# Performance work log

Hardware: AMD Instinct MI355X
Metric: run time of the kernel (lower is better)

The kernel has to match this reference:

```python
"""Hybrid decoder trunk with parallel head groups (Hymba-style integration).

Each layer: RMSNorm -> one combined input projection whose columns are split among
three causal token mixers (S5 diagonal state space, chunked gMLP spatial gating,
multi-scale trailing mean pooling), each widened with a SiLU gate path of its own width
-> concatenation over head groups -> one output projection -> residual add.
A final RMSNorm follows the last layer.

Inputs : x (BATCH, SEQ, D_MODEL) float32 plus per-layer parameters stacked on a leading DEPTH axis.
Output : (BATCH, SEQ, D_MODEL)
"""
import math
import jax, jax.numpy as jnp
from jax import lax
import numpy as np

D_MODEL = 2048
BATCH = 4
SEQ = 8192
DEPTH = 2

MIX_WIDTH = D_MODEL
S5_WIDTH = MIX_WIDTH // 4
SGU_WIDTH = MIX_WIDTH // 2
POOL_WIDTH = MIX_WIDTH - S5_WIDTH - SGU_WIDTH
S5_GROUP_CH = 16
S5_GROUPS = S5_WIDTH // S5_GROUP_CH
S5_STATE = 64
DT_MIN = 0.001
DT_MAX = 0.1
CHUNK = 128
SGU_HEAD_DIM = 128
SGU_HEADS = SGU_WIDTH // SGU_HEAD_DIM
POOL_WINDOWS = (2, 4, 8, 16)
POOL_GROUPS = len(POOL_WINDOWS)
POOL_GROUP_CH = POOL_WIDTH // POOL_GROUPS
SPLIT_SIZES = (S5_WIDTH, SGU_WIDTH, SGU_WIDTH, POOL_WIDTH, S5_WIDTH, SGU_WIDTH, POOL_WIDTH)
IN_COLS = sum(SPLIT_SIZES)
SPLIT_POINTS = tuple(int(s) for s in np.cumsum(SPLIT_SIZES)[:-1])
RMS_EPS = 1e-6
LN_EPS = 1e-5


def rms_norm(x, g):
    xf = x.astype(jnp.float32)
    y = xf * lax.rsqrt(jnp.mean(xf * xf, axis=-1, keepdims=True) + RMS_EPS)
    return (y * g.astype(jnp.float32)).astype(x.dtype)


def s5_mixer(xa, lam_re, lam_im, b_re, b_im, c_re, c_im, d_skip, log_dt, w_glu, b_glu):
    bsz, seq, _ = xa.shape
    f32 = jnp.float32
    xg = xa.astype(f32).reshape(bsz, seq, S5_GROUPS, S5_GROUP_CH)
    lam = lax.complex(lam_re.astype(f32), lam_im.astype(f32))
    dt = jnp.exp(log_dt.astype(f32))[:, None]
    lam_bar = jnp.exp(lam * dt)
    b = lax.complex(b_re.astype(f32), b_im.astype(f32))
    b_bar = ((lam_bar - 1.0) / lam)[..., None] * b
    c = lax.complex(c_re.astype(f32), c_im.astype(f32))
    bu = jnp.einsum('blgh,gph->blgp', xg.astype(jnp.complex64), b_bar)
    a = jnp.broadcast_to(lam_bar, (1, seq) + lam_bar.shape)

    def combine(left, right):
        a_l, b_l = left
        a_r, b_r = right
        return a_r * a_l, a_r * b_l + b_r

    _, states = lax.associative_scan(combine, (a, bu), axis=1)
    y = jnp.einsum('blgp,ghp->blgh', states, c).real + d_skip.astype(f32) * xg
    y = jax.nn.gelu(y.reshape(bsz, seq, S5_WIDTH)).astype(xa.dtype)
    return y * jax.nn.sigmoid(y @ w_glu + b_glu)


def sgu_mixer(u, v, ln_g, ln_b, w_s, b_s):
    bsz, seq, _ = v.shape
    u = jax.nn.gelu(u)
    vf = jax.nn.gelu(v).astype(jnp.float32)
    mu = jnp.mean(vf, axis=-1, keepdims=True)
    var = jnp.mean(jnp.square(vf - mu), axis=-1, keepdims=True)
    vn = ((vf - mu) * lax.rsqrt(var + LN_EPS) * ln_g.astype(jnp.float32)
          + ln_b.astype(jnp.float32)).astype(v.dtype)
    vn = vn.reshape(bsz, seq // CHUNK, CHUNK, SGU_HEADS, SGU_HEAD_DIM)
    causal = jnp.tril(jnp.ones((CHUNK, CHUNK), dtype=bool))
    ws = jnp.where(causal[None], w_s, jnp.zeros_like(w_s))
    s = jnp.einsum('hts,bcshd->bcthd', ws, vn) + jnp.transpose(b_s)[:, :, None]
    return u * s.reshape(bsz, seq, SGU_WIDTH)


def pool_mixer(xc, w_pool, pool_scale):
    bsz, seq, _ = xc.shape
    xg = xc.astype(jnp.float32).reshape(bsz, seq, POOL_GROUPS, POOL_GROUP_CH)
    cs = jnp.cumsum(xg, axis=1)
    pos = jnp.arange(1, seq + 1, dtype=jnp.float32)[None, :, None]
    outs = []
    for g, w in enumerate(POOL_WINDOWS):
        c = cs[:, :, g]
        lagged = jnp.pad(c[:, :seq - w], ((0, 0), (w, 0), (0, 0)))
        mean = (c - lagged) / jnp.minimum(pos, float(w))
        outs.append(mean - xg[:, :, g])
    p = jnp.stack(outs, axis=2).astype(xc.dtype)
    y = jnp.einsum('blgc,gcd->blgd', p, w_pool).reshape(bsz, seq, POOL_WIDTH)
    return y * pool_scale


def setup_inputs(seed: int = 0) -> dict:
    key = jax.random.key(seed)
    ks = jax.random.split(key, 24)
    f32 = jnp.float32
    nrm = lambda k, shape: jax.random.normal(k, shape, dtype=f32)
    L, D = DEPTH, D_MODEL
    G, P, H = S5_GROUPS, S5_STATE, S5_GROUP_CH
    x = nrm(ks[0], (BATCH, SEQ, D))
    norm_g = 1.0 + 0.02 * nrm(ks[1], (L, D))
    w_in = nrm(ks[2], (L, D, IN_COLS)) * D ** -0.5
    lam_re = -0.5 + 0.01 * nrm(ks[3], (L, G, P))
    lam_im = math.pi * jnp.arange(P, dtype=f32)[None, None, :] + 0.01 * nrm(ks[4], (L, G, P))
    b_re = nrm(ks[5], (L, G, P, H)) * (2.0 * H) ** -0.5
    b_im = nrm(ks[6], (L, G, P, H)) * (2.0 * H) ** -0.5
    c_re = nrm(ks[7], (L, G, H, P)) * P ** -0.5
    c_im = nrm(ks[8], (L, G, H, P)) * P ** -0.5
    d_skip = nrm(ks[9], (L, G, H))
    log_dt = jax.random.uniform(ks[10], (L, G), dtype=f32,
                                minval=math.log(DT_MIN), maxval=math.log(DT_MAX))
    w_glu = nrm(ks[11], (L, S5_WIDTH, S5_WIDTH)) * S5_WIDTH ** -0.5
    b_glu = 0.01 * nrm(ks[12], (L, S5_WIDTH))
    ln_g = 1.0 + 0.02 * nrm(ks[13], (L, SGU_WIDTH))
    ln_b = 0.02 * nrm(ks[14], (L, SGU_WIDTH))
    w_s = nrm(ks[15], (L, SGU_HEADS, CHUNK, CHUNK)) * CHUNK ** -0.5
    b_s = 1.0 + 0.02 * nrm(ks[16], (L, SGU_HEADS, CHUNK))
    w_pool = nrm(ks[17], (L, POOL_GROUPS, POOL_GROUP_CH, POOL_GROUP_CH)) * POOL_GROUP_CH ** -0.5
    pool_scale = 1.0 + 0.1 * nrm(ks[18], (L, POOL_WIDTH))
    w_out = nrm(ks[19], (L, MIX_WIDTH, D)) * MIX_WIDTH ** -0.5
    final_g = 1.0 + 0.02 * nrm(ks[20], (D,))
    return {'x': x, 'norm_g': norm_g, 'w_in': w_in, 'lam_re': lam_re, 'lam_im': lam_im,
            'b_re': b_re, 'b_im': b_im, 'c_re': c_re, 'c_im': c_im, 'd_skip': d_skip,
            'log_dt': log_dt, 'w_glu': w_glu, 'b_glu': b_glu, 'ln_g': ln_g, 'ln_b': ln_b,
            'w_s': w_s, 'b_s': b_s, 'w_pool': w_pool, 'pool_scale': pool_scale,
            'w_out': w_out, 'final_g': final_g}


def reference(x, norm_g, w_in, lam_re, lam_im, b_re, b_im, c_re, c_im, d_skip, log_dt,
              w_glu, b_glu, ln_g, ln_b, w_s, b_s, w_pool, pool_scale, w_out, final_g):
    for i in range(DEPTH):
        h = rms_norm(x, norm_g[i])
        z = h @ w_in[i]
        xa, u, v, xc, ga, gb, gc = jnp.split(z, SPLIT_POINTS, axis=-1)
        ya = s5_mixer(xa, lam_re[i], lam_im[i], b_re[i], b_im[i], c_re[i], c_im[i],
                      d_skip[i], log_dt[i], w_glu[i], b_glu[i]) * jax.nn.silu(ga)
        yb = sgu_mixer(u, v, ln_g[i], ln_b[i], w_s[i], b_s[i]) * jax.nn.silu(gb)
        yc = pool_mixer(xc, w_pool[i], pool_scale[i]) * jax.nn.silu(gc)
        y = jnp.concatenate([ya.astype(x.dtype), yb.astype(x.dtype), yc.astype(x.dtype)], axis=-1)
        x = x + y @ w_out[i]
    return rms_norm(x, final_g)
```

## Files before the change

kernel.hip:

```cpp
#include <hip/hip_runtime.h>
#include <cstdio>
#include <cstdint>

#ifndef MK_MULTI
#define MK_MULTI 0
#endif

#define LAS __attribute__((address_space(3)))
#define GAS __attribute__((address_space(1)))
typedef unsigned short bf16_t;
typedef short bf16x8 __attribute__((ext_vector_type(8)));
typedef float f32x4 __attribute__((ext_vector_type(4)));
typedef float f32x2 __attribute__((ext_vector_type(2)));
typedef unsigned u32x4 __attribute__((ext_vector_type(4)));
typedef unsigned u32x2 __attribute__((ext_vector_type(2)));
typedef unsigned long long u64;

constexpr int DM = 2048, NB = 4, SEQ = 8192, DEPTH = 2, MTOK = NB * SEQ;
constexpr int S5W = 512, SGUW = 1024, POOLW = 512, INC = 5120;
constexpr int S5G = 32, S5H = 16, S5P = 64;
constexpr int NSEG = MTOK / 16, SEGB = SEQ / 16; constexpr int WA_ROWS = 3584, WB_ROWS = 1536;
constexpr float RMS_EPS = 1e-6f, LN_EPS = 1e-5f;
constexpr float SSQ_SCALE = 16777216.0f;

// ... 250 lines not shown
                    w.z = cvt_pk_bf16(gelu_f(a1[0]) * silu_f(g1[0]), gelu_f(a1[1]) * silu_f(g1[1])); w.w = cvt_pk_bf16(gelu_f(a1[2]) * silu_f(g1[2]), gelu_f(a1[3]) * silu_f(g1[3]));
                    *(u32x4*)((bf16_t*)(ws + WS_UG) + (size_t)row * 1024 + u.cb + cw) = w; }
            return;
        }
        bf16_t* base = (bf16_t*)(ws + (type == 2 ? WS_XC : WS_SG)); const int ld = type == 3 ? 1024 : 512;
#pragma unroll
        for (int ai = 0; ai < 2; ++ai)
#pragma unroll
            for (int m = 0; m < 4; ++m) { const int row = row0 + ai * 128 + m * 16; const float rs = rstd_of(row); bf16_t* rowp = base + (size_t)row * ld + u.cb + cw;
#pragma unroll
                for (int bj = 0; bj < 2; ++bj) { f32x4 v0 = acc[ai][bj][m][0] * rs, v1 = acc[ai][bj][m][1] * rs;
                    if (type == 3) {
#pragma unroll
                        for (int e = 0; e < 4; ++e) { v0[e] = silu_f(v0[e]); v1[e] = silu_f(v1[e]); } }
                    u32x4 w; w.x = cvt_pk_bf16(v0[0], v0[1]); w.y = cvt_pk_bf16(v0[2], v0[3]); w.z = cvt_pk_bf16(v1[0], v1[1]); w.w = cvt_pk_bf16(v1[2], v1[3]);
                    *(u32x4*)(rowp + bj * 128) = w; } }
    }
};
struct EpiMix {
    unsigned char* ws; int l;
    __device__ __forceinline__ void operator()(const f32x4 (&acc)[2][2][4][2], const Unit& u, int wr, int wc, int fr, int fq) const {
        const int row0 = u.pm * 256 + wr * 64 + fr, cw = u.cb + wc * 32 + 8 * fq;
        const bf16_t* YG = (const bf16_t*)(ws + WS_YG); const bf16_t* SG = (const bf16_t*)(ws + WS_SG); bf16_t* Y = (bf16_t*)(ws + WS_Y);
        const float* bglu = (const float*)(ws + WS_PAR) + PAR_BGLU + l * S5W; const float* pscale = (const float*)(ws + WS_PAR) + PAR_PSC + l * POOLW;
        f32x4 cv[2][2];
#pragma unroll
        for (int bj = 0; bj < 2; ++bj)
#pragma unroll
            for (int n = 0; n < 2; ++n) cv[bj][n] = *(const f32x4*)((u.type == 0 ? bglu : pscale) + cw + bj * 128 + 4 * n);
#pragma unroll
        for (int ai = 0; ai < 2; ++ai)
#pragma unroll
            for (int m = 0; m < 4; ++m) { const int row = row0 + ai * 128 + m * 16;
#pragma unroll
                for (int bj = 0; bj < 2; ++bj) { const int col = cw + bj * 128; const f32x4 a0 = acc[ai][bj][m][0], a1 = acc[ai][bj][m][1]; float o[8];
                    if (u.type == 0) {
                        const u32x4 yg = *(const u32x4*)(YG + (size_t)row * 512 + col), sg = *(const u32x4*)(SG + (size_t)row * 1024 + col);
                        o[0] = bf_lo(yg.x) * sigmoid_f(a0[0] + cv[bj][0][0]) * bf_lo(sg.x); o[1] = bf_hi(yg.x) * sigmoid_f(a0[1] + cv[bj][0][1]) * bf_hi(sg.x);
                        o[2] = bf_lo(yg.y) * sigmoid_f(a0[2] + cv[bj][0][2]) * bf_lo(sg.y); o[3] = bf_hi(yg.y) * sigmoid_f(a0[3] + cv[bj][0][3]) * bf_hi(sg.y);
                        o[4] = bf_lo(yg.z) * sigmoid_f(a1[0] + cv[bj][1][0]) * bf_lo(sg.z); o[5] = bf_hi(yg.z) * sigmoid_f(a1[1] + cv[bj][1][1]) * bf_hi(sg.z);
                        o[6] = bf_lo(yg.w) * sigmoid_f(a1[2] + cv[bj][1][2]) * bf_lo(sg.w); o[7] = bf_hi(yg.w) * sigmoid_f(a1[3] + cv[bj][1][3]) * bf_hi(sg.w);
                        u32x4 w; w.x = cvt_pk_bf16(o[0], o[1]); w.y = cvt_pk_bf16(o[2], o[3]); w.z = cvt_pk_bf16(o[4], o[5]); w.w = cvt_pk_bf16(o[6], o[7]);
                        *(u32x4*)(Y + (size_t)row * DM + col) = w;
                    } else {
                        const u32x4 sg = *(const u32x4*)(SG + (size_t)row * 1024 + 512 + col);
                        o[0] = a0[0] * cv[bj][0][0] * bf_lo(sg.x); o[1] = a0[1] * cv[bj][0][1] * bf_hi(sg.x); o[2] = a0[2] * cv[bj][0][2] * bf_lo(sg.y); o[3] = a0[3] * cv[bj][0][3] * bf_hi(sg.y);
                        o[4] = a1[0] * cv[bj][1][0] * bf_lo(sg.z); o[5] = a1[1] * cv[bj][1][1] * bf_hi(sg.z); o[6] = a1[2] * cv[bj][1][2] * bf_lo(sg.w); o[7] = a1[3] * cv[bj][1][3] * bf_hi(sg.w);
                        u32x4 w; w.x = cvt_pk_bf16(o[0], o[1]); w.y = cvt_pk_bf16(o[2], o[3]); w.z = cvt_pk_bf16(o[4], o[5]); w.w = cvt_pk_bf16(o[6], o[7]);
                        *(u32x4*)(Y + (size_t)row * DM + 1536 + col) = w;
                    } } }
    }
};
struct EpiOut {
    const float* base; float* out; unsigned char* ws; int l; int do_ssq;
    __device__ __forceinline__ void operator()(const f32x4 (&acc)[2][2][4][2], const Unit& u, int wr, int wc, int fr, int fq) const {
        const int row0 = u.pm * 256 + wr * 64 + fr, cw = u.cb + wc * 32 + 8 * fq;
        bf16_t* XB = (bf16_t*)(ws + WS_XB); u64* ssq_next = (u64*)(ws + WS_SSQ) + (size_t)(l + 1) * MTOK;
#pragma unroll
        for (int ai = 0; ai < 2; ++ai)
#pragma unroll
            for (int m = 0; m < 4; ++m) { const int row = row0 + ai * 128 + m * 16; float s = 0.f;
#pragma unroll
                for (int bj = 0; bj < 2; ++bj) { const size_t off = (size_t)row * DM + cw + bj * 128;
                    const f32x4 v0 = *(const f32x4*)(base + off) + acc[ai][bj][m][0], v1 = *(const f32x4*)(base + off + 4) + acc[ai][bj][m][1];
                    *(f32x4*)(out + off) = v0; *(f32x4*)(out + off + 4) = v1;
                    u32x4 w; w.x = cvt_pk_bf16(v0[0], v0[1]); w.y = cvt_pk_bf16(v0[2], v0[3]); w.z = cvt_pk_bf16(v1[0], v1[1]); w.w = cvt_pk_bf16(v1[2], v1[3]);
                    *(u32x4*)(XB + off) = w;
                    s += (v0[0] * v0[0] + v0[1] * v0[1]) + (v0[2] * v0[2] + v0[3] * v0[3]) + (v1[0] * v1[0] + v1[1] * v1[1]) + (v1[2] * v1[2] + v1[3] * v1[3]); }
                s += __shfl_xor(s, 16); s += __shfl_xor(s, 32);
                if (fq == 0 && do_ssq) atomicAdd(ssq_next + row, (u64)(s * SSQ_SCALE)); }
    }
};

#define XB_TMO      128
#define XB_XCNT(j)  (256  + 64 * (j))
#define XB_XSUB(j)  (1280 + 64 * (j))
#define XB_XGEN(j)  (2304 + 64 * (j))
#define XB_TOP      3328
#define XB_TOPGEN   3392
#define XCD_BAR_WORDS 3456
#define XB_SPIN_CAP (1u << 18)
__device__ __forceinline__ unsigned xb_ld(unsigned* p)              { return __hip_atomic_load(p, __ATOMIC_RELAXED, __HIP_MEMORY_SCOPE_AGENT); }
__device__ __forceinline__ unsigned xb_add(unsigned* p, unsigned v) { return __hip_atomic_fetch_add(p, v, __ATOMIC_RELAXED, __HIP_MEMORY_SCOPE_AGENT); }
__device__ __forceinline__ unsigned xb_xcc_id() { return (unsigned)__builtin_amdgcn_s_getreg((3 << 11) | 20) & 0xFu; }
#define XB_SPIN(cond, bar) do { unsigned _sp = 0; while (cond) { __builtin_amdgcn_s_sleep(1); \
    if ((++_sp & 255u) == 0u) { if (xb_ld(&(bar)[XB_TMO])) break; if (_sp > XB_SPIN_CAP) { atomicAdd(&(bar)[XB_TMO], 1u); break; } } } } while (0)
struct XcdBarrier { unsigned* bar; unsigned x; volatile LAS unsigned* st; };
__device__ __forceinline__ XcdBarrier xcd_barrier_post(unsigned* bar, volatile LAS unsigned* st) {
    XcdBarrier b; b.bar = bar; b.x = xb_xcc_id(); b.st = st;
    if (threadIdx.x == 0) (void)xb_add(&bar[XB_XCNT(b.x)], 1u);
    return b;
}
__device__ __forceinline__ void xcd_barrier_complete(unsigned* bar, unsigned x, unsigned& nloc, unsigned& nx) {
    const unsigned G = gridDim.x * gridDim.y * gridDim.z;
    unsigned sum, cnt, mine, sp = 0u;
    for (;;) {
        sum = 0u; cnt = 0u; mine = 0u;
#pragma unroll
        for (unsigned j = 0; j < 16; ++j) { const unsigned c = xb_ld(&bar[XB_XCNT(j)]); sum += c; cnt += (c > 0u) ? 1u : 0u; mine = (j == x) ? c : mine; }
        if (sum == G) break;
        __builtin_amdgcn_s_sleep(1);
        if ((++sp & 255u) == 0u) { if (xb_ld(&bar[XB_TMO])) break; if (sp > XB_SPIN_CAP) { atomicAdd(&bar[XB_TMO], 1u); break; } }
    }
    nloc = mine > 0u ? mine : 1u; nx = cnt > 0u ? cnt : 1u;
}
__device__ __forceinline__ void xcd_barrier(const XcdBarrier& b) {
    asm volatile("s_waitcnt vmcnt(0)" ::: "memory");
    __syncthreads();
    if (threadIdx.x == 0) {
        unsigned* bar = b.bar;
        __builtin_amdgcn_s_waitcnt(0);
        unsigned nloc = b.st[0], nx = b.st[1];
        if (nloc == 0u) { xcd_barrier_complete(bar, b.x, nloc, nx); b.st[0] = nloc; b.st[1] = nx; }
        const unsigned old = xb_add(&bar[XB_XSUB(b.x)], 1u);
        const unsigned gen = old / nloc;
        if (old + 1u == (gen + 1u) * nloc) {
            __builtin_amdgcn_fence(__ATOMIC_RELEASE, "agent");
            asm volatile("s_waitcnt vmcnt(0)" ::: "memory");
            const unsigned og = xb_add(&bar[XB_TOP], 1u);
            const unsigned tg = og / nx;
            if (og + 1u == (tg + 1u) * nx) xb_add(&bar[XB_TOPGEN], 1u);
            else XB_SPIN(xb_ld(&bar[XB_TOPGEN]) == tg, bar);
            __builtin_amdgcn_fence(__ATOMIC_ACQUIRE, "agent");
            xb_add(&bar[XB_XGEN(b.x)], 1u);
            asm volatile("s_waitcnt vmcnt(0)" ::: "memory");
        } else {
            XB_SPIN(xb_ld(&bar[XB_XGEN(b.x)]) == gen, bar);
            __builtin_amdgcn_fence(__ATOMIC_ACQUIRE, "agent");
            asm volatile("s_waitcnt vmcnt(0)" ::: "memory");
        }
    }
    __syncthreads();
}

constexpr int NWAVES = 8, NTHR = 512;
constexpr int RING_BYTES = 131072, LDSCTL_OFF = RING_BYTES, LDS_BYTES = 147456;
struct Args { const float* in[21]; float* out; unsigned char* ws; int ph_lo, ph_hi; };
struct Frame {
    LAS unsigned char* lds; int tid, lane, wave, vcu, G, gw, NGW; unsigned char* ws;
};
__device__ __forceinline__ Frame mkframe(unsigned char* ws, LAS unsigned char* lds, int wave_s) {
    Frame F; int tid = (wave_s << 6) | (int)__builtin_amdgcn_mbcnt_hi(~0u, __builtin_amdgcn_mbcnt_lo(~0u, 0u)); asm volatile("" : "+v"(tid)); int bx = blockIdx.x, G = gridDim.x; asm volatile("" : "+s"(bx), "+s"(G));
    F.lds = lds; F.tid = tid; F.lane = tid & 63; F.wave = __builtin_amdgcn_readfirstlane(tid >> 6);
    F.G = G; F.vcu = (G % 8 == 0) ? (bx % 8) * (G / 8) + bx / 8 : bx;
    F.gw = F.vcu * 8 + F.wave; F.NGW = G * 8; F.ws = ws; return F;
}
#define MFMA16(a, b, c) __builtin_amdgcn_mfma_f32_16x16x32_bf16((a), (b), (c), 0, 0, 0)

__device__ __forceinline__ void p0_transpose_item(const float* W, int K, int N, const float* gk, bf16_t* WT, int kb, int n0src, int rowdst, LAS float* scr, int lane) {
    const int k0 = 64 * kb;
#pragma unroll 8
    for (int i = 0; i < 32; ++i) { const int kk = 2 * i + (lane >> 5); float v = W[(size_t)(k0 + kk) * N + n0src + (lane & 31)]; if (gk) v *= gk[k0 + kk]; scr[kk * 33 + (lane & 31)] = v; }
    asm volatile("s_waitcnt lgkmcnt(0)" ::: "memory");
    const int c = lane & 7;
#pragma unroll
    for (int j = 0; j < 4; ++j) { const int n = (lane >> 3) + 8 * j; const LAS float* s = scr + (8 * c) * 33 + n;
        u32x4 o; o.x = cvt_pk_bf16(s[0 * 33], s[1 * 33]); o.y = cvt_pk_bf16(s[2 * 33], s[3 * 33]); o.z = cvt_pk_bf16(s[4 * 33], s[5 * 33]); o.w = cvt_pk_bf16(s[6 * 33], s[7 * 33]);
        *(u32x4*)(WT + (size_t)(rowdst + n) * K + k0 + 8 * c) = o; }
    asm volatile("s_waitcnt lgkmcnt(0)" ::: "memory");
}
__device__ __forceinline__ void win_map(int s, int& isB, int& row) {
    isB = 0;
    if (s < 512) { isB = 1; row = s; }
    else if (s < 1536) { const int j = (s - 512) >> 7, i = (s - 512) & 127; row = 256 * j + i; }
    else if (s < 2560) { isB = 1; row = 512 + (s - 1536); }
    else if (s < 3072) row = 2048 + (s - 2560);
    else if (s < 3584) row = 2560 + (s - 3072);
    else if (s < 4608) { const int j = (s - 3584) >> 7, i = (s - 3584) & 127; row = 256 * j + 128 + i; }
    else row = 3072 + (s - 4608);
}
__device__ __forceinline__ void p0_prologue(const Frame& F, const Args& a) {
    const float* x = a.in[0]; const float* norm_g = a.in[1]; const float* w_in = a.in[2];
    const float *lam_re = a.in[3], *lam_im = a.in[4], *b_re = a.in[5], *b_im = a.in[6], *log_dt = a.in[10];
    const float *w_glu = a.in[11], *w_s = a.in[15], *w_pool = a.in[17], *w_out = a.in[19];
    unsigned char* ws = F.ws;
    LAS float* scr = (LAS float*)(F.lds + F.wave * 16384);
    constexpr int I_IN = 32 * 160, I_OUT = 32 * 64, I_GLU = 8 * 16, I_ALL = 2 * (I_IN + I_OUT + I_GLU);
    for (int it = F.gw; it < I_ALL; it += F.NGW) {
        int r = it; const int l = r / (I_IN + I_OUT + I_GLU); r -= l * (I_IN + I_OUT + I_GLU);
        if (r < I_IN) { const int kb = r / 160, nb = r % 160; int isB, row; win_map(32 * nb, isB, row);
            if (32 * nb >= 2560 && 32 * nb < 3072) {
                const int dq = 32 * nb - 2560, g = dq >> 7, k0 = 64 * kb, cc = F.lane & 15, qq = F.lane >> 4;
                bf16_t* WT = (bf16_t*)(ws + WS_WA) + (size_t)l * WA_ROWS * DM;
                f32x4 accq[4][2];
#pragma unroll
                for (int mt = 0; mt < 4; ++mt) { accq[mt][0] = (f32x4){0.f, 0.f, 0.f, 0.f}; accq[mt][1] = (f32x4){0.f, 0.f, 0.f, 0.f}; }
#pragma unroll
                for (int ks = 0; ks < 4; ++ks) {
                    bf16x8 bq[2];
#pragma unroll
                    for (int nt = 0; nt < 2; ++nt) { const float* wp = w_pool + (((size_t)l * 4 + g) * 128 + 32 * ks + 8 * qq) * 128 + (dq & 127) + 16 * nt + cc; u32x4 p;
                        p.x = pk_bf16_c(wp[0], wp[128]); p.y = pk_bf16_c(wp[256], wp[384]); p.z = pk_bf16_c(wp[512], wp[640]); p.w = pk_bf16_c(wp[768], wp[896]); bq[nt] = __builtin_bit_cast(bf16x8, p); }
#pragma unroll
                    for (int mt = 0; mt < 4; ++mt) { const int k = k0 + 16 * mt + cc; const float gs = norm_g[l * DM + k];
                        const f32x4* ap = (const f32x4*)(w_in + ((size_t)l * DM + k) * INC + 2560 + 128 * g + 32 * ks + 8 * qq); const f32x4 a0 = ap[0] * gs, a1 = ap[1] * gs; u32x4 p;
                        p.x = pk_bf16_c(a0[0], a0[1]); p.y = pk_bf16_c(a0[2], a0[3]); p.z = pk_bf16_c(a1[0], a1[1]); p.w = pk_bf16_c(a1[2], a1[3]); const bf16x8 aq = __builtin_bit_cast(bf16x8, p);
                        accq[mt][0] = MFMA16(aq, bq[0], accq[mt][0]); accq[mt][1] = MFMA16(aq, bq[1], accq[mt][1]); } }
#pragma unroll
                for (int mt = 0; mt < 4; ++mt)
#pragma unroll
                    for (int nt = 0; nt < 2; ++nt) { u32x2 o; o.x = cvt_pk_bf16(accq[mt][nt][0], accq[mt][nt][1]); o.y = cvt_pk_bf16(accq[mt][nt][2], accq[mt][nt][3]);
                        *(u32x2*)(WT + (size_t)(row + 16 * nt + cc) * DM + k0 + 16 * mt + 4 * qq) = o; }
                continue; }
            bf16_t* dst = isB ? (bf16_t*)(ws + WS_WB) + (size_t)l * WB_ROWS * DM : (bf16_t*)(ws + WS_WA) + (size_t)l * WA_ROWS * DM;
            p0_transpose_item(w_in + (size_t)l * DM * INC, DM, INC, norm_g + l * DM, dst, kb, 32 * nb, row, scr, F.lane); continue; }
        r -= I_IN;
        if (r < I_OUT) { const int kb = r / 64, nb = r % 64;
            p0_transpose_item(w_out + (size_t)l * DM * DM, DM, DM, nullptr, (bf16_t*)(ws + WS_WOUT) + (size_t)l * DM * DM, kb, 32 * nb, 32 * nb, scr, F.lane); continue; }
        r -= I_OUT;
        { const int kb = r / 16, nb = r % 16;
            p0_transpose_item(w_glu + (size_t)l * 512 * 512, 512, 512, nullptr, (bf16_t*)(ws + WS_WGLU) + (size_t)l * 512 * 512, kb, 32 * nb, 32 * nb, scr, F.lane); }
    }
    { bf16_t* XB = (bf16_t*)(ws + WS_XB); u64* ssq0 = (u64*)(ws + WS_SSQ);
      for (int m = F.gw; m < MTOK; m += F.NGW) {
          const f32x4* xr = (const f32x4*)(x + (size_t)m * DM) + F.lane; u32x2* o = (u32x2*)(XB + (size_t)m * DM) + F.lane; float s = 0.f;
#pragma unroll
          for (int j = 0; j < 8; ++j) { const f32x4 v = xr[64 * j]; s += (v[0] * v[0] + v[1] * v[1]) + (v[2] * v[2] + v[3] * v[3]);
              u32x2 w; w.x = cvt_pk_bf16(v[0], v[1]); w.y = cvt_pk_bf16(v[2], v[3]); o[64 * j] = w; }
          s = wave_sum(s);
          if (F.lane == 0) ssq0[m] = (u64)(s * SSQ_SCALE);
      } }
    const int gt = F.vcu * NTHR + F.tid, NGT = F.G * NTHR;
    { u64* ssq = (u64*)(ws + WS_SSQ) + MTOK; for (int i = gt; i < 2 * MTOK; i += NGT) ssq[i] = 0ull; }
    { float* PAR = (float*)(ws + WS_PAR);
      for (int i = gt; i < PAR_N; i += NGT) { float v;
          if (i < PAR_LNG) v = a.in[12][i - PAR_BGLU]; else if (i < PAR_LNB) v = a.in[13][i - PAR_LNG]; else if (i < PAR_BS) v = a.in[14][i - PAR_LNB];
          else if (i < PAR_PSC) v = a.in[16][i - PAR_BS]; else if (i < PAR_FG) v = a.in[18][i - PAR_PSC]; else v = a.in[20][i - PAR_FG];
          PAR[i] = v; } }
    { bf16_t* WSG = (bf16_t*)(ws + WS_WSG);
      for (int i = gt; i < 2 * 8 * 128 * 128; i += NGT) { const int s = i & 127, t = (i >> 7) & 127; WSG[i] = (bf16_t)(cvt_pk_bf16(s <= t ? w_s[i] : 0.f, 0.f) & 0xffffu); }
    }
    { f32x2* POW = (f32x2*)(ws + WS_POW); f32x2* BBAR = (f32x2*)(ws + WS_BBAR);
      for (int i = gt; i < 2 * S5G * S5P; i += NGT) { const int lg = i >> 6;
          const double dt = exp((double)log_dt[lg]), lr = (double)lam_re[i], li = (double)lam_im[i];
          for (int n = 0; n <= 16; ++n) { const double mg = exp(lr * dt * n), th = li * dt * n; POW[(size_t)i * 17 + n] = (f32x2){(float)(mg * cos(th)), (float)(mg * sin(th))}; }
          const double mg = exp(lr * dt), th = li * dt, nr = mg * cos(th) - 1.0, ni = mg * sin(th), den = lr * lr + li * li;
          const double qr = (nr * lr + ni * li) / den, qi = (ni * lr - nr * li) / den;
          for (int h = 0; h < 16; ++h) { const double br = (double)b_re[(size_t)i * 16 + h], bi = (double)b_im[(size_t)i * 16 + h];
              BBAR[(size_t)i * 16 + h] = (f32x2){(float)(qr * br - qi * bi), (float)(qr * bi + qi * br)}; } } }
}
__device__ __forceinline__ void s5_tables_a(const Frame& F, const Args& a) {
    const float *c_re = a.in[7], *c_im = a.in[8], *d_skip = a.in[9];
    unsigned char* ws = F.ws; const f32x2* POW = (const f32x2*)(ws + WS_POW); const f32x2* BBAR = (const f32x2*)(ws + WS_BBAR);
    const int gt = F.vcu * NTHR + F.tid, NGT = F.G * NTHR;
    float* KT = (float*)(ws + WS_KT);
    for (int i = gt; i < 2 * S5G * 16 * 256; i += NGT) {
        const int h2 = i & 15, h = (i >> 4) & 15, d = (i >> 8) & 15, lg = i >> 12; float s = 0.f;
        for (int p = 0; p < 64; ++p) { const f32x2 pw = POW[((size_t)lg * 64 + p) * 17 + d], bb = BBAR[((size_t)lg * 64 + p) * 16 + h2];
            const float cr = c_re[((size_t)lg * 16 + h) * 64 + p], ci = c_im[((size_t)lg * 16 + h) * 64 + p];
            const float zr = pw.x * bb.x - pw.y * bb.y, zi = pw.x * bb.y + pw.y * bb.x; s += cr * zr - ci * zi; }
        if (d == 0 && h == h2) s += d_skip[lg * 16 + h];
        KT[i] = s; }
    bf16_t* WEND = (bf16_t*)(ws + WS_WEND);
    for (int i = gt; i < 2 * S5G * 128 * 256; i += NGT) {
        const int t = i & 15, h = (i >> 4) & 15, p2 = (i >> 8) & 127, lg = i >> 15, p = p2 & 63;
        const f32x2 pw = POW[((size_t)lg * 64 + p) * 17 + (15 - t)], bb = BBAR[((size_t)lg * 64 + p) * 16 + h];
        const float v = p2 < 64 ? pw.x * bb.x - pw.y * bb.y : pw.x * bb.y + pw.y * bb.x;
        WEND[i] = (bf16_t)(cvt_pk_bf16(v, 0.f) & 0xffffu); }
    bf16_t* WS5 = (bf16_t*)(ws + WS_WS5);
    for (int i = gt; i < 2 * S5G * 256 * 128; i += NGT) {
        const int p2 = i & 127, row = (i >> 7) & 255, lg = i >> 15, p = p2 & 63, rr = row >> 4, t = 4 * (rr >> 2) + ((row >> 2) & 3), h = 4 * (rr & 3) + (row & 3);
        const f32x2 pw = POW[((size_t)lg * 64 + p) * 17 + (t + 1)];
        const float cr = c_re[((size_t)lg * 16 + h) * 64 + p], ci = c_im[((size_t)lg * 16 + h) * 64 + p];
        const float v = p2 < 64 ? cr * pw.x - ci * pw.y : -(cr * pw.y + ci * pw.x);
        WS5[((size_t)lg * 256 + row) * 384 + 256 + p2] = (bf16_t)(cvt_pk_bf16(v, 0.f) & 0xffffu); }
}
__device__ __forceinline__ void s5_tables_b(const Frame& F) {
    unsigned char* ws = F.ws; const float* KT = (const float*)(ws + WS_KT); bf16_t* WS5 = (bf16_t*)(ws + WS_WS5);
    const int gt = F.vcu * NTHR + F.tid, NGT = F.G * NTHR;
    for (int i = gt; i < 2 * S5G * 256 * 256; i += NGT) {
        const int k = i & 255, row = (i >> 8) & 255, lg = i >> 16, rr = row >> 4, t = 4 * (rr >> 2) + ((row >> 2) & 3), h = 4 * (rr & 3) + (row & 3), h2 = k >> 4, t2 = k & 15;
        const float v = t2 <= t ? KT[(((size_t)lg * 16 + (t - t2)) * 16 + h) * 16 + h2] : 0.f;
        WS5[((size_t)lg * 256 + row) * 384 + k] = (bf16_t)(cvt_pk_bf16(v, 0.f) & 0xffffu); }
}

__device__ __forceinline__ void p2_ln(const Frame& F, const float* ln_g, const float* ln_b, bf16_t* DST) {
    bf16_t* GVT = (bf16_t*)(F.ws + WS_GVT);
    LAS float* red = (LAS float*)F.lds;
    LAS float* stat = (LAS float*)(F.lds + 32768);
    const int o = F.tid & 15, r0 = F.tid >> 4;
    for (int c = F.vcu; c < MTOK / 128; c += F.G) {
        bf16_t* gp = GVT + (size_t)r0 * MTOK + c * 128 + 8 * o; bf16_t* dp = DST + (size_t)r0 * MTOK + c * 128 + 8 * o;
        float s[8], q[8];
#pragma unroll
        for (int j = 0; j < 8; ++j) { s[j] = 0.f; q[j] = 0.f; }
#pragma unroll 4
        for (int i = 0; i < 32; ++i) { const u32x4 v = *(const u32x4*)(gp + (size_t)(32 * i) * MTOK);
            const float e0 = bf_lo(v.x), e1 = bf_hi(v.x), e2 = bf_lo(v.y), e3 = bf_hi(v.y), e4 = bf_lo(v.z), e5 = bf_hi(v.z), e6 = bf_lo(v.w), e7 = bf_hi(v.w);
// ... 183 lines not shown
#pragma unroll
              for (int j = 0; j < 64; ++j) { er[j] = 0.f; ei[j] = 0.f; } }
          float sr = 0.f, si = 0.f;
#pragma unroll
          for (int j = 0; j < 64; ++j) { const float nr = l16.x * sr - l16.y * si + er[j], ni = l16.x * si + l16.y * sr + ei[j]; sr = nr; si = ni; }
          ends[sc * 64 + p] = (f32x2){sr, si};
          float mr = l16.x, mi = l16.y;
#pragma unroll
          for (int k = 0; k < 6; ++k) { const float tr = mr * mr - mi * mi, ti = 2.f * mr * mi; mr = tr; mi = ti; }
          __syncthreads();
          float cr = 0.f, ci = 0.f;
          for (int k = 0; k < sc; ++k) { const f32x2 e = ends[k * 64 + p]; const float nr = mr * cr - mi * ci + e.x, ni = mr * ci + mi * cr + e.y; cr = nr; ci = ni; }
          if ((sc >> 2) == half) { sr = cr; si = ci; LAS unsigned char* rowp = car + ((sc & 3) * 64) * CAR_ROWB + 2 * p;
#pragma unroll
              for (int j = 0; j < 64; ++j) { *(LAS bf16_t*)(rowp + j * CAR_ROWB) = (bf16_t)f2bf_rne(sr); *(LAS bf16_t*)(rowp + j * CAR_ROWB + 128) = (bf16_t)f2bf_rne(si);
                  const float nr = l16.x * sr - l16.y * si + er[j], ni = l16.x * si + l16.y * sr + ei[j]; sr = nr; si = ni; } }
          __syncthreads(); }
        bf16x8 aw[2][12];
#pragma unroll
        for (int rr = 0; rr < 2; ++rr)
#pragma unroll
            for (int ks = 0; ks < 12; ++ks) aw[rr][ks] = *(const bf16x8*)(WS5 + ((size_t)g * 256 + 16 * (2 * w + rr) + c) * 384 + 32 * ks + 8 * q);
        const bf16_t* xw = XAT + (size_t)(16 * g + 2 * w + (q >> 1)) * MTOK + 8 * (q & 1);
        const int segbase = b * SEGB + half * 256;
        LAS unsigned char* xfr = F.lds + 256 * CAR_ROWB + 4096;
        u32x4 pre[4];
#pragma unroll
        for (int s = 0; s < 4; ++s) pre[s] = *(const u32x4*)(xw + (size_t)(segbase + s * 16 + c) * 16);
#pragma unroll 1
        for (int sg4 = 0; sg4 < 4; ++sg4) {
#pragma unroll
            for (int s = 0; s < 4; ++s) *(LAS u32x4*)(xfr + ((s * 8 + w) * 64 + F.lane) * 16) = pre[s];
            if (sg4 < 3) {
#pragma unroll
                for (int s = 0; s < 4; ++s) pre[s] = *(const u32x4*)(xw + (size_t)(segbase + (4 * (sg4 + 1) + s) * 16 + c) * 16); }
            __syncthreads();
#pragma unroll
            for (int s = 0; s < 4; ++s) { const int st = 4 * sg4 + s, seg = segbase + st * 16 + c;
                f32x4 a0 = (f32x4){0.f, 0.f, 0.f, 0.f}, a1 = (f32x4){0.f, 0.f, 0.f, 0.f};
#pragma unroll
                for (int ks = 0; ks < 4; ++ks) { const bf16x8 bc = *(const LAS bf16x8*)(car + (st * 16 + c) * CAR_ROWB + 64 * ks + 16 * q); a0 = MFMA16(aw[0][8 + ks], bc, a0); a1 = MFMA16(aw[1][8 + ks], bc, a1); }
#pragma unroll
                for (int ks = 0; ks < 8; ++ks) { const bf16x8 bx = *(const LAS bf16x8*)(xfr + ((s * 8 + ks) * 64 + F.lane) * 16); a0 = MFMA16(aw[0][ks], bx, a0); a1 = MFMA16(aw[1][ks], bx, a1); }
                const int m = seg * 16 + 4 * (w >> 1) + q; u32x4 o;
                o.x = cvt_pk_bf16(gelu_f(a0[0]), gelu_f(a0[1])); o.y = cvt_pk_bf16(gelu_f(a0[2]), gelu_f(a0[3])); o.z = cvt_pk_bf16(gelu_f(a1[0]), gelu_f(a1[1])); o.w = cvt_pk_bf16(gelu_f(a1[2]), gelu_f(a1[3]));
                *(u32x4*)(YG + (size_t)m * 512 + 16 * g + 8 * (w & 1)) = o; }
            __syncthreads();
        }
        __syncthreads();
    }
}

__device__ __forceinline__ void p_final(const Frame& F, float* out, const float* final_g) {
    const u64* ssq = (const u64*)(F.ws + WS_SSQ) + 2 * (size_t)MTOK;
    for (int m = F.gw; m < MTOK; m += F.NGW) {
        const float rs = rsqrtf((float)ssq[m] * (1.0f / (SSQ_SCALE * (float)DM)) + RMS_EPS);
        f32x4* xr = (f32x4*)(out + (size_t)m * DM) + F.lane; const f32x4* gr = (const f32x4*)final_g + F.lane;
#pragma unroll
        for (int j = 0; j < 8; ++j) { const f32x4 v = xr[64 * j], g = gr[64 * j]; xr[64 * j] = v * rs * g; }
    }
}

constexpr int N_PHASES = 12;
#ifndef PROBE_PHASE
#define PROBE_PHASE (-1)
#endif
#ifndef PROBE_REPS
#define PROBE_REPS 1
#endif
#ifndef PROBE_SUB
#define PROBE_SUB 0
#endif
__global__ void __launch_bounds__(NTHR, 2) hybrid_fwd(Args args) {
    extern __shared__ __attribute__((aligned(16))) unsigned char lds_raw[];
    LAS unsigned char* lds = (LAS unsigned char*)lds_raw;
    volatile LAS unsigned* MISC = (volatile LAS unsigned*)(lds + LDSCTL_OFF);
    if (threadIdx.x < 64) MISC[threadIdx.x] = 0u;
    const int wave_s = __builtin_amdgcn_readfirstlane(threadIdx.x >> 6);
    __syncthreads();
    unsigned char* ws0 = args.ws;
    XcdBarrier bar; bar.bar = (unsigned*)(ws0 + WS_CTL) + 1024; bar.x = 0; bar.st = nullptr;
#if !MK_MULTI
    bar = xcd_barrier_post((unsigned*)(ws0 + WS_CTL) + 1024, MISC + 8);
#endif
#pragma unroll 1
    for (int ph = args.ph_lo; ph < args.ph_hi; ++ph) {
        const int l = ph == 0 ? 0 : (ph - 1) / 5, sub = ph == 0 ? 0 : (ph == N_PHASES - 1 ? 6 : 1 + (ph - 1) % 5);
        const int nrep = (ph == PROBE_PHASE) ? PROBE_REPS : 1;
#pragma unroll 1
        for (int rep = 0; rep < nrep; ++rep) {
            unsigned char* ws = ws0; asm volatile("" : "+s"(ws));
            int bx = blockIdx.x, gx = gridDim.x; asm volatile("" : "+s"(bx), "+s"(gx));
            if (sub == 0) { const Frame F = mkframe(ws, lds, wave_s); p0_prologue(F, args); }
            else if (sub == 1) {
                if (l == 0 && rep == 0) { const Frame F = mkframe(ws, lds, wave_s); s5_tables_a(F, args); }
                SchedIn S{gx, bx, l, (const char*)ws};
                EpiIn E{ws, l};
                pg8::gemm_phase<EpiIn, SchedIn, true, true>(lds, wave_s, DM, DM, DM, S, E);
            } else if (sub == 2) {
                const Frame F = mkframe(ws, lds, wave_s);
                if (l == 0 && rep == 0) s5_tables_b(F);
                if (PROBE_SUB == 0 || PROBE_SUB == 1 || rep == 0) m1_sgu(F, l);
                if (PROBE_SUB == 0 || PROBE_SUB == 2 || rep == 0) m1_send(F, l);
                if (PROBE_SUB == 0 || PROBE_SUB == 3 || rep == 0) p2_pool(F, l);
            } else if (sub == 3) { const Frame F = mkframe(ws, lds, wave_s); m3_s5(F, l); }
            else if (sub == 4) {
                SchedMix S{gx, bx, l, (const char*)ws};
                EpiMix E{ws, l};
                pg8::gemm_phase<EpiMix, SchedMix, true, true>(lds, wave_s, 512, 512, 512, S, E);
            } else if (sub == 5) {
                const float* base_x = l == 0 ? args.in[0] : args.out;
                SchedOut S{gx, bx, l, (const char*)ws};
                EpiOut E{base_x, args.out, ws, l, rep == 0 ? 1 : 0};
                pg8::gemm_phase<EpiOut, SchedOut, true, true>(lds, wave_s, DM, DM, DM, S, E);
            } else { const Frame F = mkframe(ws, lds, wave_s); p_final(F, args.out, (const float*)(ws + WS_PAR) + PAR_FG); }
#if !MK_MULTI
            if (rep + 1 < nrep) xcd_barrier(bar);
#endif
        }
#if !MK_MULTI
        if (ph + 1 < args.ph_hi) xcd_barrier(bar);
#endif
    }
}

extern "C" void kernel_launch(void* const* d_in, const int* in_sizes, int n_in, void* d_out, int out_size, void* d_ws, size_t ws_size, hipStream_t stream) {
    static int grid = 0;
    if (grid == 0) {
        if (n_in != 21 || in_sizes[0] != MTOK * DM || out_size != MTOK * DM || ws_size < WS_END) { fprintf(stderr, "kernel_launch: unexpected shapes (n_in %d, in0 %d, out %d, ws %zu)\n", n_in, n_in > 0 ? in_sizes[0] : -1, out_size, ws_size); grid = -1; return; }
        int dev = 0, cus = 0, per_cu = 0;
        if (hipGetDevice(&dev) != hipSuccess || hipDeviceGetAttribute(&cus, hipDeviceAttributeMultiprocessorCount, dev) != hipSuccess) { grid = -1; return; }
        if (hipFuncSetAttribute((const void*)hybrid_fwd, hipFuncAttributeMaxDynamicSharedMemorySize, LDS_BYTES) != hipSuccess) { fprintf(stderr, "kernel_launch: hipFuncSetAttribute failed\n"); grid = -1; return; }
        if (hipOccupancyMaxActiveBlocksPerMultiprocessor(&per_cu, (const void*)hybrid_fwd, NTHR, LDS_BYTES) != hipSuccess || per_cu < 1) { fprintf(stderr, "kernel_launch: occupancy query says %d blocks per CU\n", per_cu); per_cu = 1; }
        (void)hipGetLastError();
        grid = cus;
    }
    if (grid < 0) return;
    (void)hipMemsetAsync((char*)d_ws + WS_CTL, 0, CTL_ZERO_BYTES, stream);
    Args a{};
    for (int i = 0; i < 21; ++i) a.in[i] = (const float*)d_in[i];
    a.out = (float*)d_out; a.ws = (unsigned char*)d_ws;
#if MK_MULTI
    for (int ph = 0; ph < N_PHASES; ++ph) { a.ph_lo = ph; a.ph_hi = ph + 1; hipLaunchKernelGGL(hybrid_fwd, dim3(grid), dim3(NTHR), LDS_BYTES, stream, a); }
#else
    a.ph_lo = 0; a.ph_hi = N_PHASES;
    void* kargs[] = {&a};
    hipError_t e = hipLaunchCooperativeKernel((const void*)hybrid_fwd, dim3(grid), dim3(NTHR), kargs, LDS_BYTES, stream);
    if (e != hipSuccess) fprintf(stderr, "kernel_launch: cooperative launch failed: %s (grid %d)\n", hipGetErrorString(e), grid);
#endif
}
```

Before: 2.517 ms.

## Keep residual stream in bf16 only and widen weight-transpose tiles to 64

The output-projection epilogue no longer reads and writes the fp32 residual in global memory. It reads the bf16 copy XB, adds the accumulator, and writes bf16 back, so the final RMSNorm now reads bf16 XB. This removes two fp32 passes over a 32K x 2048 tensor per layer, but the residual stream loses fp32 precision across layers. The weight-transpose prologue is also rewritten to use 64x64 tiles with vector loads, a larger LDS scratch and a bigger LDS allocation, and the S5 power table is computed with a flattened parallel loop.

```diff
diff --git a/kernel.hip b/kernel.hip
--- a/kernel.hip
+++ b/kernel.hip
@@ -326,7 +326,7 @@
     }
 };
 struct EpiOut {
-    const float* base; float* out; unsigned char* ws; int l; int do_ssq;
+    unsigned char* ws; int l; int do_ssq;
     __device__ __forceinline__ void operator()(const f32x4 (&acc)[2][2][4][2], const Unit& u, int wr, int wc, int fr, int fq) const {
         const int row0 = u.pm * 256 + wr * 64 + fr, cw = u.cb + wc * 32 + 8 * fq;
         bf16_t* XB = (bf16_t*)(ws + WS_XB); u64* ssq_next = (u64*)(ws + WS_SSQ) + (size_t)(l + 1) * MTOK;
@@ -335,12 +335,13 @@
 #pragma unroll
             for (int m = 0; m < 4; ++m) { const int row = row0 + ai * 128 + m * 16; float s = 0.f;
 #pragma unroll
-                for (int bj = 0; bj < 2; ++bj) { const size_t off = (size_t)row * DM + cw + bj * 128;
-                    const f32x4 v0 = *(const f32x4*)(base + off) + acc[ai][bj][m][0], v1 = *(const f32x4*)(base + off + 4) + acc[ai][bj][m][1];
-                    *(f32x4*)(out + off) = v0; *(f32x4*)(out + off + 4) = v1;
-                    u32x4 w; w.x = cvt_pk_bf16(v0[0], v0[1]); w.y = cvt_pk_bf16(v0[2], v0[3]); w.z = cvt_pk_bf16(v1[0], v1[1]); w.w = cvt_pk_bf16(v1[2], v1[3]);
+                for (int bj = 0; bj < 2; ++bj) { const size_t off = (size_t)row * DM + cw + bj * 128; const u32x4 xb = *(const u32x4*)(XB + off);
+                    const f32x4 a0 = acc[ai][bj][m][0], a1 = acc[ai][bj][m][1];
+                    const float v0 = bf_lo(xb.x) + a0[0], v1 = bf_hi(xb.x) + a0[1], v2 = bf_lo(xb.y) + a0[2], v3 = bf_hi(xb.y) + a0[3];
+                    const float v4 = bf_lo(xb.z) + a1[0], v5 = bf_hi(xb.z) + a1[1], v6 = bf_lo(xb.w) + a1[2], v7 = bf_hi(xb.w) + a1[3];
+                    u32x4 w; w.x = cvt_pk_bf16(v0, v1); w.y = cvt_pk_bf16(v2, v3); w.z = cvt_pk_bf16(v4, v5); w.w = cvt_pk_bf16(v6, v7);
                     *(u32x4*)(XB + off) = w;
-                    s += (v0[0] * v0[0] + v0[1] * v0[1]) + (v0[2] * v0[2] + v0[3] * v0[3]) + (v1[0] * v1[0] + v1[1] * v1[1]) + (v1[2] * v1[2] + v1[3] * v1[3]); }
+                    s += (v0 * v0 + v1 * v1) + (v2 * v2 + v3 * v3) + (v4 * v4 + v5 * v5) + (v6 * v6 + v7 * v7); }
                 s += __shfl_xor(s, 16); s += __shfl_xor(s, 32);
                 if (fq == 0 && do_ssq) atomicAdd(ssq_next + row, (u64)(s * SSQ_SCALE)); }
     }
@@ -408,7 +409,7 @@
 }
 
 constexpr int NWAVES = 8, NTHR = 512;
-constexpr int RING_BYTES = 131072, LDSCTL_OFF = RING_BYTES, LDS_BYTES = 147456;
+constexpr int RING_BYTES = 131072, LDS_BYTES = 163840, LDSCTL_OFF = LDS_BYTES - 512;
 struct Args { const float* in[21]; float* out; unsigned char* ws; int ph_lo, ph_hi; };
 struct Frame {
     LAS unsigned char* lds; int tid, lane, wave, vcu, G, gw, NGW; unsigned char* ws;
@@ -421,16 +422,18 @@
 }
 #define MFMA16(a, b, c) __builtin_amdgcn_mfma_f32_16x16x32_bf16((a), (b), (c), 0, 0, 0)
 
-__device__ __forceinline__ void p0_transpose_item(const float* W, int K, int N, const float* gk, bf16_t* WT, int kb, int n0src, int rowdst, LAS float* scr, int lane) {
-    const int k0 = 64 * kb;
+constexpr int P0_SCR = 64 * 65 * 4;
+__device__ __forceinline__ void p0_transpose64(const float* W, int K, int N, const float* gk, bf16_t* WT, int kb, int n0src, int rowdst, LAS float* scr, int lane) {
+    const int k0 = 64 * kb, c4 = lane & 15, rsub = lane >> 4;
 #pragma unroll 8
-    for (int i = 0; i < 32; ++i) { const int kk = 2 * i + (lane >> 5); float v = W[(size_t)(k0 + kk) * N + n0src + (lane & 31)]; if (gk) v *= gk[k0 + kk]; scr[kk * 33 + (lane & 31)] = v; }
+    for (int i = 0; i < 16; ++i) { const int kk = 4 * i + rsub; f32x4 v = *(const f32x4*)(W + (size_t)(k0 + kk) * N + n0src + 4 * c4); if (gk) v = v * gk[k0 + kk];
+        scr[(4 * c4 + 0) * 65 + kk] = v[0]; scr[(4 * c4 + 1) * 65 + kk] = v[1]; scr[(4 * c4 + 2) * 65 + kk] = v[2]; scr[(4 * c4 + 3) * 65 + kk] = v[3]; }
     asm volatile("s_waitcnt lgkmcnt(0)" ::: "memory");
-    const int c = lane & 7;
-#pragma unroll
-    for (int j = 0; j < 4; ++j) { const int n = (lane >> 3) + 8 * j; const LAS float* s = scr + (8 * c) * 33 + n;
-        u32x4 o; o.x = cvt_pk_bf16(s[0 * 33], s[1 * 33]); o.y = cvt_pk_bf16(s[2 * 33], s[3 * 33]); o.z = cvt_pk_bf16(s[4 * 33], s[5 * 33]); o.w = cvt_pk_bf16(s[6 * 33], s[7 * 33]);
-        *(u32x4*)(WT + (size_t)(rowdst + n) * K + k0 + 8 * c) = o; }
+    const int ck = lane & 7;
+#pragma unroll
+    for (int j = 0; j < 8; ++j) { const int n = 8 * j + (lane >> 3); const LAS float* s = scr + n * 65 + 8 * ck;
+        u32x4 o; o.x = cvt_pk_bf16(s[0], s[1]); o.y = cvt_pk_bf16(s[2], s[3]); o.z = cvt_pk_bf16(s[4], s[5]); o.w = cvt_pk_bf16(s[6], s[7]);
+        *(u32x4*)(WT + (size_t)(rowdst + n) * K + k0 + 8 * ck) = o; }
     asm volatile("s_waitcnt lgkmcnt(0)" ::: "memory");
 }
 __device__ __forceinline__ void win_map(int s, int& isB, int& row) {
@@ -448,42 +451,43 @@
     const float *lam_re = a.in[3], *lam_im = a.in[4], *b_re = a.in[5], *b_im = a.in[6], *log_dt = a.in[10];
     const float *w_glu = a.in[11], *w_s = a.in[15], *w_pool = a.in[17], *w_out = a.in[19];
     unsigned char* ws = F.ws;
-    LAS float* scr = (LAS float*)(F.lds + F.wave * 16384);
-    constexpr int I_IN = 32 * 160, I_OUT = 32 * 64, I_GLU = 8 * 16, I_ALL = 2 * (I_IN + I_OUT + I_GLU);
+    LAS float* scr = (LAS float*)(F.lds + F.wave * P0_SCR);
+    constexpr int I_IN = 32 * 72, I_Q = 32 * 16, I_OUT = 32 * 32, I_GLU = 8 * 8, I_L = I_IN + I_Q + I_OUT + I_GLU, I_ALL = 2 * I_L;
     for (int it = F.gw; it < I_ALL; it += F.NGW) {
-        int r = it; const int l = r / (I_IN + I_OUT + I_GLU); r -= l * (I_IN + I_OUT + I_GLU);
-        if (r < I_IN) { const int kb = r / 160, nb = r % 160; int isB, row; win_map(32 * nb, isB, row);
-            if (32 * nb >= 2560 && 32 * nb < 3072) {
-                const int dq = 32 * nb - 2560, g = dq >> 7, k0 = 64 * kb, cc = F.lane & 15, qq = F.lane >> 4;
-                bf16_t* WT = (bf16_t*)(ws + WS_WA) + (size_t)l * WA_ROWS * DM;
-                f32x4 accq[4][2];
-#pragma unroll
-                for (int mt = 0; mt < 4; ++mt) { accq[mt][0] = (f32x4){0.f, 0.f, 0.f, 0.f}; accq[mt][1] = (f32x4){0.f, 0.f, 0.f, 0.f}; }
-#pragma unroll
-                for (int ks = 0; ks < 4; ++ks) {
-                    bf16x8 bq[2];
-#pragma unroll
-                    for (int nt = 0; nt < 2; ++nt) { const float* wp = w_pool + (((size_t)l * 4 + g) * 128 + 32 * ks + 8 * qq) * 128 + (dq & 127) + 16 * nt + cc; u32x4 p;
-                        p.x = pk_bf16_c(wp[0], wp[128]); p.y = pk_bf16_c(wp[256], wp[384]); p.z = pk_bf16_c(wp[512], wp[640]); p.w = pk_bf16_c(wp[768], wp[896]); bq[nt] = __builtin_bit_cast(bf16x8, p); }
-#pragma unroll
-                    for (int mt = 0; mt < 4; ++mt) { const int k = k0 + 16 * mt + cc; const float gs = norm_g[l * DM + k];
-                        const f32x4* ap = (const f32x4*)(w_in + ((size_t)l * DM + k) * INC + 2560 + 128 * g + 32 * ks + 8 * qq); const f32x4 a0 = ap[0] * gs, a1 = ap[1] * gs; u32x4 p;
-                        p.x = pk_bf16_c(a0[0], a0[1]); p.y = pk_bf16_c(a0[2], a0[3]); p.z = pk_bf16_c(a1[0], a1[1]); p.w = pk_bf16_c(a1[2], a1[3]); const bf16x8 aq = __builtin_bit_cast(bf16x8, p);
-                        accq[mt][0] = MFMA16(aq, bq[0], accq[mt][0]); accq[mt][1] = MFMA16(aq, bq[1], accq[mt][1]); } }
-#pragma unroll
-                for (int mt = 0; mt < 4; ++mt)
-#pragma unroll
-                    for (int nt = 0; nt < 2; ++nt) { u32x2 o; o.x = cvt_pk_bf16(accq[mt][nt][0], accq[mt][nt][1]); o.y = cvt_pk_bf16(accq[mt][nt][2], accq[mt][nt][3]);
-                        *(u32x2*)(WT + (size_t)(row + 16 * nt + cc) * DM + k0 + 16 * mt + 4 * qq) = o; }
-                continue; }
+        int r = it; const int l = r / I_L; r -= l * I_L;
+        if (r < I_Q) {
+            const int kb = r >> 4, nb = r & 15, dq = 32 * nb, g = dq >> 7, k0 = 64 * kb, cc = F.lane & 15, qq = F.lane >> 4, row = 2048 + dq;
+            bf16_t* WT = (bf16_t*)(ws + WS_WA) + (size_t)l * WA_ROWS * DM;
+            f32x4 accq[4][2];
+#pragma unroll
+            for (int mt = 0; mt < 4; ++mt) { accq[mt][0] = (f32x4){0.f, 0.f, 0.f, 0.f}; accq[mt][1] = (f32x4){0.f, 0.f, 0.f, 0.f}; }
+#pragma unroll
+            for (int ks = 0; ks < 4; ++ks) {
+                bf16x8 bq[2];
+#pragma unroll
+                for (int nt = 0; nt < 2; ++nt) { const float* wp = w_pool + (((size_t)l * 4 + g) * 128 + 32 * ks + 8 * qq) * 128 + (dq & 127) + 16 * nt + cc; u32x4 p;
+                    p.x = pk_bf16_c(wp[0], wp[128]); p.y = pk_bf16_c(wp[256], wp[384]); p.z = pk_bf16_c(wp[512], wp[640]); p.w = pk_bf16_c(wp[768], wp[896]); bq[nt] = __builtin_bit_cast(bf16x8, p); }
+#pragma unroll
+                for (int mt = 0; mt < 4; ++mt) { const int k = k0 + 16 * mt + cc; const float gs = norm_g[l * DM + k];
+                    const f32x4* ap = (const f32x4*)(w_in + ((size_t)l * DM + k) * INC + 2560 + 128 * g + 32 * ks + 8 * qq); const f32x4 a0 = ap[0] * gs, a1 = ap[1] * gs; u32x4 p;
+                    p.x = pk_bf16_c(a0[0], a0[1]); p.y = pk_bf16_c(a0[2], a0[3]); p.z = pk_bf16_c(a1[0], a1[1]); p.w = pk_bf16_c(a1[2], a1[3]); const bf16x8 aq = __builtin_bit_cast(bf16x8, p);
+                    accq[mt][0] = MFMA16(aq, bq[0], accq[mt][0]); accq[mt][1] = MFMA16(aq, bq[1], accq[mt][1]); } }
+#pragma unroll
+            for (int mt = 0; mt < 4; ++mt)
+#pragma unroll
+                for (int nt = 0; nt < 2; ++nt) { u32x2 o; o.x = cvt_pk_bf16(accq[mt][nt][0], accq[mt][nt][1]); o.y = cvt_pk_bf16(accq[mt][nt][2], accq[mt][nt][3]);
+                    *(u32x2*)(WT + (size_t)(row + 16 * nt + cc) * DM + k0 + 16 * mt + 4 * qq) = o; }
+            continue; }
+        r -= I_Q;
+        if (r < I_IN) { const int kb = r / 72, j = r % 72, sb = 64 * (j < 40 ? j : j + 8); int isB, row; win_map(sb, isB, row);
             bf16_t* dst = isB ? (bf16_t*)(ws + WS_WB) + (size_t)l * WB_ROWS * DM : (bf16_t*)(ws + WS_WA) + (size_t)l * WA_ROWS * DM;
-            p0_transpose_item(w_in + (size_t)l * DM * INC, DM, INC, norm_g + l * DM, dst, kb, 32 * nb, row, scr, F.lane); continue; }
+            p0_transpose64(w_in + (size_t)l * DM * INC, DM, INC, norm_g + l * DM, dst, kb, sb, row, scr, F.lane); continue; }
         r -= I_IN;
-        if (r < I_OUT) { const int kb = r / 64, nb = r % 64;
-            p0_transpose_item(w_out + (size_t)l * DM * DM, DM, DM, nullptr, (bf16_t*)(ws + WS_WOUT) + (size_t)l * DM * DM, kb, 32 * nb, 32 * nb, scr, F.lane); continue; }
+        if (r < I_OUT) { const int kb = r >> 5, nb = r & 31;
+            p0_transpose64(w_out + (size_t)l * DM * DM, DM, DM, nullptr, (bf16_t*)(ws + WS_WOUT) + (size_t)l * DM * DM, kb, 64 * nb, 64 * nb, scr, F.lane); continue; }
         r -= I_OUT;
-        { const int kb = r / 16, nb = r % 16;
-            p0_transpose_item(w_glu + (size_t)l * 512 * 512, 512, 512, nullptr, (bf16_t*)(ws + WS_WGLU) + (size_t)l * 512 * 512, kb, 32 * nb, 32 * nb, scr, F.lane); }
+        { const int kb = r >> 3, nb = r & 7;
+            p0_transpose64(w_glu + (size_t)l * 512 * 512, 512, 512, nullptr, (bf16_t*)(ws + WS_WGLU) + (size_t)l * 512 * 512, kb, 64 * nb, 64 * nb, scr, F.lane); }
     }
     { bf16_t* XB = (bf16_t*)(ws + WS_XB); u64* ssq0 = (u64*)(ws + WS_SSQ);
       for (int m = F.gw; m < MTOK; m += F.NGW) {
@@ -505,9 +509,10 @@
       for (int i = gt; i < 2 * 8 * 128 * 128; i += NGT) { const int s = i & 127, t = (i >> 7) & 127; WSG[i] = (bf16_t)(cvt_pk_bf16(s <= t ? w_s[i] : 0.f, 0.f) & 0xffffu); }
     }
     { f32x2* POW = (f32x2*)(ws + WS_POW); f32x2* BBAR = (f32x2*)(ws + WS_BBAR);
+      for (int e = gt; e < 2 * S5G * S5P * 17; e += NGT) { const int i = e / 17, n = e - 17 * i; const double dt = exp((double)log_dt[i >> 6]);
+          const double mg = exp((double)lam_re[i] * dt * n), th = (double)lam_im[i] * dt * n; POW[e] = (f32x2){(float)(mg * cos(th)), (float)(mg * sin(th))}; }
       for (int i = gt; i < 2 * S5G * S5P; i += NGT) { const int lg = i >> 6;
           const double dt = exp((double)log_dt[lg]), lr = (double)lam_re[i], li = (double)lam_im[i];
-          for (int n = 0; n <= 16; ++n) { const double mg = exp(lr * dt * n), th = li * dt * n; POW[(size_t)i * 17 + n] = (f32x2){(float)(mg * cos(th)), (float)(mg * sin(th))}; }
           const double mg = exp(lr * dt), th = li * dt, nr = mg * cos(th) - 1.0, ni = mg * sin(th), den = lr * lr + li * li;
           const double qr = (nr * lr + ni * li) / den, qi = (ni * lr - nr * li) / den;
           for (int h = 0; h < 16; ++h) { const double br = (double)b_re[(size_t)i * 16 + h], bi = (double)b_im[(size_t)i * 16 + h];
@@ -797,12 +802,14 @@
 }
 
 __device__ __forceinline__ void p_final(const Frame& F, float* out, const float* final_g) {
-    const u64* ssq = (const u64*)(F.ws + WS_SSQ) + 2 * (size_t)MTOK;
+    const u64* ssq = (const u64*)(F.ws + WS_SSQ) + 2 * (size_t)MTOK; const bf16_t* XB = (const bf16_t*)(F.ws + WS_XB);
     for (int m = F.gw; m < MTOK; m += F.NGW) {
         const float rs = rsqrtf((float)ssq[m] * (1.0f / (SSQ_SCALE * (float)DM)) + RMS_EPS);
-        f32x4* xr = (f32x4*)(out + (size_t)m * DM) + F.lane; const f32x4* gr = (const f32x4*)final_g + F.lane;
-#pragma unroll
-        for (int j = 0; j < 8; ++j) { const f32x4 v = xr[64 * j], g = gr[64 * j]; xr[64 * j] = v * rs * g; }
+        const u32x4* xr = (const u32x4*)(XB + (size_t)m * DM) + F.lane; f32x4* orow = (f32x4*)(out + (size_t)m * DM) + 2 * F.lane; const f32x4* gr = (const f32x4*)final_g + 2 * F.lane;
+#pragma unroll
+        for (int j = 0; j < 4; ++j) { const u32x4 v = xr[64 * j]; const f32x4 g0 = gr[128 * j], g1 = gr[128 * j + 1];
+            orow[128 * j] = (f32x4){bf_lo(v.x) * rs * g0[0], bf_hi(v.x) * rs * g0[1], bf_lo(v.y) * rs * g0[2], bf_hi(v.y) * rs * g0[3]};
+            orow[128 * j + 1] = (f32x4){bf_lo(v.z) * rs * g1[0], bf_hi(v.z) * rs * g1[1], bf_lo(v.w) * rs * g1[2], bf_hi(v.w) * rs * g1[3]}; }
     }
 }
 
@@ -854,9 +861,8 @@
                 EpiMix E{ws, l};
                 pg8::gemm_phase<EpiMix, SchedMix, true, true>(lds, wave_s, 512, 512, 512, S, E);
             } else if (sub == 5) {
-                const float* base_x = l == 0 ? args.in[0] : args.out;
                 SchedOut S{gx, bx, l, (const char*)ws};
-                EpiOut E{base_x, args.out, ws, l, rep == 0 ? 1 : 0};
+                EpiOut E{ws, l, rep == 0 ? 1 : 0};
                 pg8::gemm_phase<EpiOut, SchedOut, true, true>(lds, wave_s, DM, DM, DM, S, E);
             } else { const Frame F = mkframe(ws, lds, wave_s); p_final(F, args.out, (const float*)(ws + WS_PAR) + PAR_FG); }
 #if !MK_MULTI
```

New measurement: 2.302 ms. 1.09x faster.
